# Kernel optimization log

Hardware: AMD Instinct MI355X
Metric: run time of the kernel (lower is better)

Reference implementation:

```python
"""Two consecutive layers of a conditioned hybrid decoder trunk with parallel head groups (Hymba-style).

Each layer: adaLN-modulated pre-RMSNorm -> ONE combined input projection whose columns are split among
four token-mixer head groups (short gated conv, stick-breaking attention, MoBA block-sparse attention with
QK-norm + rotary, Conformer convolution module) -> concatenation -> ONE output projection -> gated residual;
then adaLN-modulated pre-RMSNorm -> squared-ReLU MLP -> gated residual. All mixers are causal.

Inputs:
  x          (BATCH, SEQ, D_MODEL) float32   residual stream
  c          (BATCH, D_MODEL)      float32   per-sequence conditioning vector
  positions  (BATCH, SEQ)          int32     absolute positions (rotary)
  per-layer parameters stacked on a leading DEPTH axis
Output:
  (BATCH, SEQ, D_MODEL)
"""
import math
import jax, jax.numpy as jnp
from jax import lax

D_MODEL = 1024
BATCH = 8
SEQ = 8192
DEPTH = 2

N_MIXERS = 4
GROUP_WIDTH = D_MODEL // N_MIXERS
MIX_WIDTH = N_MIXERS * GROUP_WIDTH
HEAD_DIM = 64
N_HEADS = GROUP_WIDTH // HEAD_DIM
IN_WIDTH = 11 * GROUP_WIDTH
SHORT_CONV_WIDTH = 3
CONFORMER_CONV_WIDTH = 31
SB_Q_BLOCK = 128
MOBA_BLOCK = 256
MOBA_TOPK = 3
MOBA_Q_CHUNK = 64
ROPE_THETA = 10000.0
D_FF = 4 * D_MODEL
EPS = 1e-6


def rms_norm(x, g):
    xf = x.astype(jnp.float32)
    y = xf * lax.rsqrt(jnp.mean(xf * xf, axis=-1, keepdims=True) + EPS)
    return (y * g.astype(jnp.float32)).astype(x.dtype)


def layer_norm(x, g, b):
    xf = x.astype(jnp.float32)
    mu = jnp.mean(xf, axis=-1, keepdims=True)
    var = jnp.mean(jnp.square(xf - mu), axis=-1, keepdims=True)
    y = (xf - mu) * lax.rsqrt(var + EPS)
    return (y * g.astype(jnp.float32) + b.astype(jnp.float32)).astype(x.dtype)


def causal_depthwise_conv(x, w):
    k = w.shape[0]
    ch = x.shape[-1]
    return lax.conv_general_dilated(
        x, w.astype(x.dtype)[:, None, :], window_strides=(1,), padding=[(k - 1, 0)],
        dimension_numbers=('NWC', 'WIO', 'NWC'), feature_group_count=ch)


def to_heads(t):
    b, s, _ = t.shape
    return t.reshape(b, s, N_HEADS, HEAD_DIM).transpose(0, 2, 1, 3)


def from_heads(t):
    b, h, s, d = t.shape
    return t.transpose(0, 2, 1, 3).reshape(b, s, h * d)


def apply_rope(t, positions):
    half = HEAD_DIM // 2
    inv_freq = jnp.exp(-math.log(ROPE_THETA) * jnp.arange(half, dtype=jnp.float32) / half)
    ang = positions.astype(jnp.float32)[:, None, :, None] * inv_freq
    cos, sin = jnp.cos(ang), jnp.sin(ang)
    tf = t.astype(jnp.float32)
    t1, t2 = tf[..., :half], tf[..., half:]
    return jnp.concatenate([t1 * cos - t2 * sin, t2 * cos + t1 * sin], axis=-1).astype(t.dtype)


def stick_breaking_attention(q, k, v):
    b, h, s, d = q.shape
    nq = s // SB_Q_BLOCK
    scale = 1.0 / math.sqrt(d)
    q_blocks = q.reshape(b, h, nq, SB_Q_BLOCK, d).transpose(2, 0, 1, 3, 4)
    starts = jnp.arange(nq, dtype=jnp.int32) * SB_Q_BLOCK
    kf = k.astype(jnp.float32)
    vf = v.astype(jnp.float32)
    kpos = jnp.arange(s, dtype=jnp.int32)

    def block(args):
        qi, start = args
        z = jnp.einsum('bhqd,bhkd->bhqk', qi.astype(jnp.float32), kf) * scale
        qpos = start + jnp.arange(SB_Q_BLOCK, dtype=jnp.int32)
        mask = kpos[None, :] < qpos[:, None]
        log_1mb = jnp.where(mask, jax.nn.log_sigmoid(-z), 0.0)
        suffix = lax.cumsum(log_1mb, axis=3, reverse=True) - log_1mb
        a = jnp.where(mask, jnp.exp(jax.nn.log_sigmoid(z) + suffix), 0.0)
        return jnp.einsum('bhqk,bhkd->bhqd', a, vf)

    out = lax.map(block, (q_blocks, starts))
    return out.transpose(1, 2, 0, 3, 4).reshape(b, h, s, d).astype(q.dtype)


def moba_attention(q, k, v):
    b, h, s, d = q.shape
    nb = -(-s // MOBA_BLOCK)
    pad = nb * MOBA_BLOCK - s
    kp = jnp.pad(k, ((0, 0), (0, 0), (0, pad), (0, 0)))
    vp = jnp.pad(v, ((0, 0), (0, 0), (0, pad), (0, 0)))
    k_blocks = kp.reshape(b, h, nb, MOBA_BLOCK, d)
    v_blocks = vp.reshape(b, h, nb, MOBA_BLOCK, d)
    k_mean = jnp.mean(k_blocks.astype(jnp.float32), axis=3)
    topk = min(MOBA_TOPK, nb)
    scale = 1.0 / math.sqrt(d)
    nq = s // MOBA_Q_CHUNK
    q_chunks = q.reshape(b, h, nq, MOBA_Q_CHUNK, d).transpose(2, 0, 1, 3, 4)
    starts = jnp.arange(nq, dtype=jnp.int32) * MOBA_Q_CHUNK
    bidx = jnp.arange(b)[:, None, None, None]
    hidx = jnp.arange(h)[None, :, None, None]
    block_ids = jnp.arange(nb, dtype=jnp.int32)

    def chunk(args):
        qi, start = args
        qf = qi.astype(jnp.float32)
        own = start // MOBA_BLOCK
        gate = jnp.einsum('bhqd,bhnd->bhqn', qf, k_mean)
        gate = jnp.where(block_ids < own, gate, -jnp.inf)
        _, idx = lax.top_k(gate, topk)
        sel_valid = jnp.arange(topk, dtype=jnp.int32) < own
        kg = k_blocks[bidx, hidx, idx].astype(jnp.float32)
        vg = v_blocks[bidx, hidx, idx].astype(jnp.float32)
        s_sel = jnp.einsum('bhqd,bhqnkd->bhqnk', qf, kg) * scale
        s_sel = jnp.where(sel_valid[:, None], s_sel, -jnp.inf)
        s_sel = s_sel.reshape(b, h, MOBA_Q_CHUNK, topk * MOBA_BLOCK)
        k_own = lax.dynamic_slice_in_dim(kp, own * MOBA_BLOCK, MOBA_BLOCK, axis=2).astype(jnp.float32)
        v_own = lax.dynamic_slice_in_dim(vp, own * MOBA_BLOCK, MOBA_BLOCK, axis=2).astype(jnp.float32)
        s_own = jnp.einsum('bhqd,bhkd->bhqk', qf, k_own) * scale
        qpos = start + jnp.arange(MOBA_Q_CHUNK, dtype=jnp.int32)
        kpos = own * MOBA_BLOCK + jnp.arange(MOBA_BLOCK, dtype=jnp.int32)
        s_own = jnp.where(kpos[None, :] <= qpos[:, None], s_own, -jnp.inf)
        p = jax.nn.softmax(jnp.concatenate([s_sel, s_own], axis=-1), axis=-1)
        p_sel, p_own = p[..., :topk * MOBA_BLOCK], p[..., topk * MOBA_BLOCK:]
        vg = vg.reshape(b, h, MOBA_Q_CHUNK, topk * MOBA_BLOCK, d)
        return (jnp.einsum('bhqm,bhqmd->bhqd', p_sel, vg)
                + jnp.einsum('bhqk,bhkd->bhqd', p_own, v_own))

    out = lax.map(chunk, (q_chunks, starts))
    return out.transpose(1, 2, 0, 3, 4).reshape(b, h, s, d).astype(q.dtype)


def qk_norm(t, g):
    return rms_norm(t, g)


def hybrid_layer(x, c_act, positions, w_ada, b_ada, g_norm1, w_in, w_sconv, w_cconv, b_cconv,
                 g_cln, b_cln, g_q, g_k, w_out, g_norm2, w_mlp1, w_mlp2):
    G = GROUP_WIDTH
    mod = (c_act @ w_ada + b_ada)[:, None, :]
    shift1, scale1, gate1, shift2, scale2, gate2 = jnp.split(mod, 6, axis=-1)

    hcur = rms_norm(x, g_norm1) * (1.0 + scale1) + shift1
    proj = hcur @ w_in
    sc_b, sc_c, sc_h = proj[..., 0:G], proj[..., G:2 * G], proj[..., 2 * G:3 * G]
    sb_q, sb_k, sb_v = proj[..., 3 * G:4 * G], proj[..., 4 * G:5 * G], proj[..., 5 * G:6 * G]
    mb_q, mb_k, mb_v = proj[..., 6 * G:7 * G], proj[..., 7 * G:8 * G], proj[..., 8 * G:9 * G]
    cf_a, cf_g = proj[..., 9 * G:10 * G], proj[..., 10 * G:11 * G]

    y_a = sc_b * causal_depthwise_conv(sc_c * sc_h, w_sconv)
    y_b = from_heads(stick_breaking_attention(to_heads(sb_q), to_heads(sb_k), to_heads(sb_v)))
    q = apply_rope(qk_norm(to_heads(mb_q), g_q), positions)
    k = apply_rope(qk_norm(to_heads(mb_k), g_k), positions)
    y_c = from_heads(moba_attention(q, k, to_heads(mb_v)))
    u = cf_a * jax.nn.sigmoid(cf_g)
    u = causal_depthwise_conv(u, w_cconv) + b_cconv
    y_d = jax.nn.silu(layer_norm(u, g_cln, b_cln))

    mix = jnp.concatenate([y_a, y_b, y_c, y_d], axis=-1) @ w_out
    x = x + gate1 * mix

    h2 = rms_norm(x, g_norm2) * (1.0 + scale2) + shift2
    f = jnp.square(jax.nn.relu(h2 @ w_mlp1)) @ w_mlp2
    return x + gate2 * f


def setup_inputs(seed: int = 0) -> dict:
    key = jax.random.key(seed)
    ks = jax.random.split(key, 18)
    nrm = jax.random.normal
    f32 = jnp.float32
    G = GROUP_WIDTH
    x = nrm(ks[0], (BATCH, SEQ, D_MODEL), f32)
    c = nrm(ks[1], (BATCH, D_MODEL), f32)
    offsets = jax.random.randint(ks[2], (BATCH, 1), 0, 4096, dtype=jnp.int32)
    positions = (offsets + jnp.arange(SEQ, dtype=jnp.int32)[None, :]).astype(jnp.int32)
    w_ada = nrm(ks[3], (DEPTH, D_MODEL, 6 * D_MODEL), f32) * (0.5 * D_MODEL ** -0.5)
    b_ada = 0.02 * nrm(ks[4], (DEPTH, 6 * D_MODEL), f32)
    g_norm1 = 1.0 + 0.05 * nrm(ks[5], (DEPTH, D_MODEL), f32)
    w_in = nrm(ks[6], (DEPTH, D_MODEL, IN_WIDTH), f32) * D_MODEL ** -0.5
    w_sconv = nrm(ks[7], (DEPTH, SHORT_CONV_WIDTH, G), f32) * SHORT_CONV_WIDTH ** -0.5
    w_cconv = nrm(ks[8], (DEPTH, CONFORMER_CONV_WIDTH, G), f32) * CONFORMER_CONV_WIDTH ** -0.5
    b_cconv = 0.02 * nrm(ks[9], (DEPTH, G), f32)
    g_cln = 1.0 + 0.05 * nrm(ks[10], (DEPTH, G), f32)
    b_cln = 0.02 * nrm(ks[11], (DEPTH, G), f32)
    g_q = 1.0 + 0.05 * nrm(ks[12], (DEPTH, HEAD_DIM), f32)
    g_k = 1.0 + 0.05 * nrm(ks[13], (DEPTH, HEAD_DIM), f32)
    w_out = nrm(ks[14], (DEPTH, MIX_WIDTH, D_MODEL), f32) * MIX_WIDTH ** -0.5
    g_norm2 = 1.0 + 0.05 * nrm(ks[15], (DEPTH, D_MODEL), f32)
    w_mlp1 = nrm(ks[16], (DEPTH, D_MODEL, D_FF), f32) * D_MODEL ** -0.5
    w_mlp2 = nrm(ks[17], (DEPTH, D_FF, D_MODEL), f32) * D_FF ** -0.5
    return {'x': x, 'c': c, 'positions': positions, 'w_ada': w_ada, 'b_ada': b_ada,
            'g_norm1': g_norm1, 'w_in': w_in, 'w_sconv': w_sconv, 'w_cconv': w_cconv,
            'b_cconv': b_cconv, 'g_cln': g_cln, 'b_cln': b_cln, 'g_q': g_q, 'g_k': g_k,
            'w_out': w_out, 'g_norm2': g_norm2, 'w_mlp1': w_mlp1, 'w_mlp2': w_mlp2}


def reference(x, c, positions, w_ada, b_ada, g_norm1, w_in, w_sconv, w_cconv, b_cconv,
              g_cln, b_cln, g_q, g_k, w_out, g_norm2, w_mlp1, w_mlp2):
    c_act = jax.nn.silu(c)
    for l in range(DEPTH):
        x = hybrid_layer(x, c_act, positions, w_ada[l], b_ada[l], g_norm1[l], w_in[l],
                         w_sconv[l], w_cconv[l], b_cconv[l], g_cln[l], b_cln[l],
                         g_q[l], g_k[l], w_out[l], g_norm2[l], w_mlp1[l], w_mlp2[l])
    return x
```

## Files before the change

kernel.hip:

```cpp
#include <hip/hip_runtime.h>
#include <hip/hip_cooperative_groups.h>
#include <cstdio>
#include <cstdint>
namespace cg = cooperative_groups;
namespace pg8 {
#define PG8_LAS __attribute__((address_space(3)))
typedef unsigned short bf16_t;
typedef short bf16x8 __attribute__((ext_vector_type(8)));
typedef float f32x4 __attribute__((ext_vector_type(4)));
typedef unsigned u32x4 __attribute__((ext_vector_type(4)));
constexpr int BM = 256, BK = 64, HALF = 128, HTB = HALF * BK * 2  , STAGE_BYTES = 8 * HTB, NXCD = 8, WGM = 8;

__host__ __device__ __forceinline__ int lds_byte(int r, int c) { const int st = (r >> 4) * 2 + (c >> 5), rr = r & 15, cc = c & 31, ob = rr * 64 + cc * 2; return st * 1024 + (ob ^ (((ob >> 9) & 1) << 5)); }
__host__ __device__ __forceinline__ void stage_rc(int b, int& R, int& C) { const int st = b / 1024, sb = b % 1024, swz = sb ^ (((sb >> 9) & 1) << 5); R = (st >> 1) * 16 + swz / 64; C = (st & 1) * 32 + (swz % 64) / 2; }
__host__ __device__ __forceinline__ int perm32(int rho) { const int n = rho >> 4, i = rho & 15; return 8 * (i >> 2) + 4 * n + (i & 3); }

struct Unit { int pm, pn; };
struct Gemm { const bf16_t* A; const bf16_t* Bt; int M, N, K; };

struct StaticOrder {
    int nM, nN, nwg, G, c;
    __host__ __device__ void init(int M, int N, int G_, int c_) { nM = M / BM; nN = N / BM; nwg = nM * nN; G = G_; c = c_; }
    __host__ __device__ bool next(int i, Unit& u) const {
        const long L = (long)i * G + c; if (L >= nwg) return false;
// ... 155 lines not shown
            PG8_WAIT_L(8); PG8_BAR; PG8_WAIT_L(0); PG8_MMA(0, 0, At, B0); PG8_BAR; PG8_SCHED;
            PG8_LDB(B1, 0, 1); PG8_STAGE(PG8_SB(0, 0), b2, voffB);
            PG8_BAR; PG8_WAIT_L(0); PG8_MMA(0, 1, At, B1); PG8_BAR;
            PG8_LDA(At, 0, 1); PG8_STAGE(PG8_SA(0, 0), a2, voffA);
            PG8_BAR; PG8_WAIT_L(0); PG8_MMA(1, 0, At, B0); PG8_BAR; PG8_SCHED;
            PG8_STAGE(PG8_SB(0, 1), b2 + hstep, voffB);
            PG8_WAIT_V(6); PG8_BAR; PG8_MMA(1, 1, At, B1); PG8_BAR;
            PG8_LDB(B0, 1, 0); PG8_SCHED; PG8_LDA(At, 1, 0); PG8_STAGE(PG8_SA(0, 1), a2 + hstep, voffA);
            PG8_WAIT_L(8); PG8_BAR; PG8_WAIT_L(0); PG8_MMA(0, 0, At, B0); PG8_BAR; PG8_SCHED;
            PG8_LDB(B1, 1, 1); PG8_STAGE(PG8_SB(1, 0), b3, voffB);
            PG8_BAR; PG8_WAIT_L(0); PG8_MMA(0, 1, At, B1); PG8_BAR;
            PG8_LDA(At, 1, 1); PG8_STAGE(PG8_SA(1, 0), a3, voffA);
            PG8_BAR; PG8_WAIT_L(0); PG8_MMA(1, 0, At, B0); PG8_BAR; PG8_SCHED;
            PG8_STAGE(PG8_SB(1, 1), b3 + hstep, voffB);
            PG8_WAIT_V(6); PG8_BAR; PG8_MMA(1, 1, At, B1); PG8_BAR;
            }
        }
        if constexpr (ALIGN_EPI) { if (wr == 0) PG8_BAR; }
        if constexpr (!Epi::AFTER_DRAIN) { E(acc, cur, wr, wc, fr, fq); S.done(cur); }
        if (!has_next) break;
#pragma unroll
        for (int a = 0; a < 2; ++a)
#pragma unroll
            for (int b = 0; b < 2; ++b)
#pragma unroll
                for (int m = 0; m < 4; ++m)
#pragma unroll
                    for (int n = 0; n < 2; ++n) acc[a][b][m][n] = (f32x4){0.f, 0.f, 0.f, 0.f};
        cur = nxt; cA = nA; cB = nB; ++ui;
        if constexpr (ALIGN_EPI) { if (wr == 1) PG8_BAR; }
    }
    PG8_WAIT_V(0);
    if constexpr (!ALIGN_EPI) { if (wr == 0) PG8_BAR; }
    PG8_BAR;
    if constexpr (Epi::AFTER_DRAIN) { E.fused(acc, cur, wr, wc, fr, fq, lds, wid, lane); S.done(cur); }
#undef PG8_SA
#undef PG8_SB
#undef PG8_STAGE
#undef PG8_LDA
#undef PG8_LDB
#undef PG8_MMA
#undef PG8_WAIT_V
#undef PG8_WAIT_L
#undef PG8_BAR
#undef PG8_SCHED
}
}

constexpr int NB = 8, SEQ = 8192, DM = 1024, MTOK = NB * SEQ, INW = 2816, FF = 4096, NWAVES = 8;
constexpr size_t MiB = 1u << 20;
constexpr size_t WS_MOD = 0, WS_KMEAN = 512 * 1024;
constexpr size_t WS_WIN = 2 * MiB, WS_WOUT = 14 * MiB, WS_W1 = 18 * MiB, WS_W2 = 34 * MiB;
constexpr size_t WS_VTSB = 50 * MiB, WS_VTMB = 82 * MiB;
constexpr size_t WS_XN = 128 * MiB, WS_Y = 256 * MiB, WS_PROJ = 384 * MiB, WS_END = 896 * MiB;
constexpr int LDS_BYTES = 135168;
constexpr int N_PHASES = 17;

typedef unsigned short bf16;
typedef short bf16x8 __attribute__((ext_vector_type(8)));
typedef float f32x4 __attribute__((ext_vector_type(4)));
typedef float f32x2 __attribute__((ext_vector_type(2)));
typedef float f32x16 __attribute__((ext_vector_type(16)));
typedef unsigned u32x4 __attribute__((ext_vector_type(4)));
typedef unsigned u32x2 __attribute__((ext_vector_type(2)));
typedef __bf16 bf16x2_t __attribute__((ext_vector_type(2)));
#define LAS __attribute__((address_space(3)))
__device__ __forceinline__ unsigned pk2(float lo, float hi) { f32x2 v = {lo, hi}; bf16x2_t b = __builtin_convertvector(v, bf16x2_t); return __builtin_bit_cast(unsigned, b); }
__device__ __forceinline__ float bflo(unsigned w) { return __uint_as_float(w << 16); }
__device__ __forceinline__ float bfhi(unsigned w) { return __uint_as_float(w & 0xffff0000u); }
__device__ __forceinline__ void unpack8(const u32x4 w, float (&f)[8]) {
    f[0] = bflo(w.x); f[1] = bfhi(w.x); f[2] = bflo(w.y); f[3] = bfhi(w.y); f[4] = bflo(w.z); f[5] = bfhi(w.z); f[6] = bflo(w.w); f[7] = bfhi(w.w); }
__device__ __forceinline__ u32x4 pack8(const float (&f)[8]) { u32x4 w; w.x = pk2(f[0], f[1]); w.y = pk2(f[2], f[3]); w.z = pk2(f[4], f[5]); w.w = pk2(f[6], f[7]); return w; }
__device__ __forceinline__ float wave_sum(float v) {
#pragma unroll
    for (int o = 1; o < 64; o <<= 1) v += __shfl_xor(v, o);
    return v;
}
__device__ __forceinline__ float ex2(float x) { return __builtin_amdgcn_exp2f(x); }
__device__ __forceinline__ float lg2(float x) { return __builtin_amdgcn_logf(x); }

struct Args { const float* in[18]; float* out; unsigned char* ws; int ph_lo, ph_hi; };

__device__ __forceinline__ void p0_transpose_item(const float* W, int K, int N, bf16* WT, LAS float* scr, int item, int lane) {
    const int nblk = N / 32, kb = item / nblk, nb = item % nblk, k0 = 64 * kb, n0 = 32 * nb;
#pragma unroll 8
    for (int i = 0; i < 32; ++i) { const int kk = 2 * i + (lane >> 5); scr[kk * 33 + (lane & 31)] = W[(size_t)(k0 + kk) * N + n0 + (lane & 31)]; }
    asm volatile("s_waitcnt lgkmcnt(0)" ::: "memory");
    const int c = lane & 7;
#pragma unroll
    for (int j = 0; j < 4; ++j) { const int n = (lane >> 3) + 8 * j; const LAS float* s = scr + (8 * c) * 33 + n;
        u32x4 o; o.x = pk2(s[0 * 33], s[1 * 33]); o.y = pk2(s[2 * 33], s[3 * 33]); o.z = pk2(s[4 * 33], s[5 * 33]); o.w = pk2(s[6 * 33], s[7 * 33]);
        *(u32x4*)(WT + (size_t)(n0 + n) * K + k0 + 8 * c) = o; }
    asm volatile("s_waitcnt lgkmcnt(0)" ::: "memory");
}

__device__ __forceinline__ void p0_prologue(const Args& a, unsigned char* lds, int tid, int lane, int wave, int bx, int G) {
    {
        float* cact = (float*)lds;
        float* red = (float*)(lds + 32768);
        const float* c = a.in[1]; const float* w_ada = a.in[3]; const float* b_ada = a.in[4];
        float* mod = (float*)(a.ws + WS_MOD);
        if (bx < 192) { for (int i = tid; i < 8192; i += 512) { const float v = c[i]; cact[i] = v / (1.f + __expf(-v)); } }
        __syncthreads();
        for (int it = bx; it < 192; it += G) {
            const int l = it / 96, cgp = it % 96;
            const float* W = w_ada + (size_t)l * 1024 * 6144 + cgp * 64 + lane;
            float acc[8];
#pragma unroll
            for (int b = 0; b < 8; ++b) acc[b] = 0.f;
// ... 151 lines not shown
            for (int e = 0; e < 8; ++e) ss += v[e] * v[e];
            ss += __shfl_xor(ss, 1); ss += __shfl_xor(ss, 2); ss += __shfl_xor(ss, 4);
            const float rstd = rsqrtf(ss * (1.f / 64.f) + 1e-6f);
            float o[8];
#pragma unroll
            for (int e = 0; e < 8; ++e) { const float y = v[e] * rstd * (which ? gkv[e] : gqv[e]); const float pt = __shfl_xor(y, 4); const f32x2 c = cs[tk * 32 + ((8 * j + e) & 31)];
                o[e] = (j < 4) ? (y * c.x - pt * c.y) : (y * c.x + pt * c.y); }
            if (which == 0) {
#pragma unroll
                for (int e = 0; e < 8; ++e) o[e] *= C2;
            } else {
#pragma unroll
                for (int e = 0; e < 8; ++e) ksum[e] += o[e];
            }
            *(u32x4*)ptr = pack8(o);
        }
        __syncthreads();
    }
#pragma unroll
    for (int e = 0; e < 8; ++e) atomicAdd(&kacc[h * 64 + 8 * j + e], ksum[e]);
    __syncthreads();
    if (tid < 256) kmean[((size_t)(b * 4 + (tid >> 6)) * 32 + n) * 64 + (tid & 63)] = kacc[tid] * (1.f / 256.f);
    __syncthreads();
}

#define MFMA32(a, b, c) __builtin_amdgcn_mfma_f32_32x32x16_bf16((a), (b), (c), 0, 0, 0)
__device__ __forceinline__ int kperm(int rho) { return (rho & 19) | ((rho & 4) << 1) | ((rho & 8) >> 1); }
__device__ __forceinline__ constexpr int kidx(int r, int hi) { return (r & 7) + 8 * hi + 16 * (r >> 3); }
__device__ __forceinline__ constexpr int crow(int r, int hi) { return (r & 3) + 8 * (r >> 2) + 4 * hi; }
constexpr float NEG = -1e30f;

__device__ __forceinline__ void load_k(bf16x8 (&kf)[4], const bf16* Kb, int key0, int lane) {
    const bf16* p = Kb + (size_t)(key0 + kperm(lane & 31)) * INW + (lane >> 5) * 8;
#pragma unroll
    for (int kk = 0; kk < 4; ++kk) kf[kk] = *(const bf16x8*)(p + 16 * kk);
}
__device__ __forceinline__ void load_v(bf16x8 (&vf)[4], const bf16* VTb, int key0, int lane) {
    const bf16* p = VTb + (size_t)(lane & 31) * SEQ + key0 + 8 * (lane >> 5);
    vf[0] = *(const bf16x8*)p; vf[1] = *(const bf16x8*)(p + 16); vf[2] = *(const bf16x8*)(p + 32 * SEQ); vf[3] = *(const bf16x8*)(p + 32 * SEQ + 16);
}
__device__ __forceinline__ void load_q(bf16x8 (&qf)[4], const bf16* Qrow0, int lane) {
    const bf16* p = Qrow0 + (size_t)(lane & 31) * INW + 8 * (lane >> 5);
#pragma unroll
    for (int kk = 0; kk < 4; ++kk) qf[kk] = *(const bf16x8*)(p + 16 * kk);
}
__device__ __forceinline__ void pv_acc(f32x16 (&o)[2], const bf16x8 (&vf)[4], const float (&a)[16]) {
    u32x4 w0, w1;
    w0.x = pk2(a[0], a[1]); w0.y = pk2(a[2], a[3]); w0.z = pk2(a[4], a[5]); w0.w = pk2(a[6], a[7]);
    w1.x = pk2(a[8], a[9]); w1.y = pk2(a[10], a[11]); w1.z = pk2(a[12], a[13]); w1.w = pk2(a[14], a[15]);
    const bf16x8 p0 = __builtin_bit_cast(bf16x8, w0), p1 = __builtin_bit_cast(bf16x8, w1);
    o[0] = MFMA32(vf[0], p0, o[0]); o[0] = MFMA32(vf[1], p1, o[0]);
    o[1] = MFMA32(vf[2], p0, o[1]); o[1] = MFMA32(vf[3], p1, o[1]);
}
__device__ __forceinline__ void store_o(bf16* Yb, const f32x16 (&o)[2], float sc, int lane) {
    bf16* p = Yb + (size_t)(lane & 31) * DM + 4 * (lane >> 5);
#pragma unroll
    for (int dh = 0; dh < 2; ++dh)
#pragma unroll
        for (int g4 = 0; g4 < 4; ++g4) { u32x2 w; w.x = pk2(o[dh][4 * g4] * sc, o[dh][4 * g4 + 1] * sc); w.y = pk2(o[dh][4 * g4 + 2] * sc, o[dh][4 * g4 + 3] * sc); *(u32x2*)(p + dh * 32 + 8 * g4) = w; }
}

constexpr float SBSC = 0.125f * 1.4426950408889634f, SBTH = -160.f;
template <bool DIAG> __device__ __forceinline__ void sb_qt(const bf16x8 (&kf)[4], const bf16x8 (&vf)[4], const bf16x8 (&qf)[4], f32x16 (&o)[2], float& carry, int ql, int hi) {
    f32x16 s = {};
#pragma unroll
    for (int kk = 0; kk < 4; ++kk) s = MFMA32(kf[kk], qf[kk], s);
    float L[16], zl[16];
    float lo = 0.f, up = 0.f;
#pragma unroll
    for (int r = 0; r < 16; ++r) { const float z = s[r] * SBSC; const float e = ex2(-fabsf(z)); const float sp = fmaxf(z, 0.f) + lg2(1.f + e);
        const bool valid = !DIAG || (kidx(r, hi) < ql);
        L[r] = valid ? -sp : 0.f; zl[r] = valid ? (z - sp) : -INFINITY;
        if (r < 8) lo += L[r]; else up += L[r]; }
    const float plo = __shfl_xor(lo, 32), pup = __shfl_xor(up, 32);
    const float offU = hi ? carry : carry + pup;
    const float offL = hi ? (carry + up + pup) : (carry + pup + up + plo);
    carry += (lo + plo) + (up + pup);
    float a[16];
    float run = offU;
#pragma unroll
    for (int r = 15; r >= 8; --r) { a[r] = ex2(zl[r] + run); run += L[r]; }
    run = offL;
#pragma unroll
    for (int r = 7; r >= 0; --r) { a[r] = ex2(zl[r] + run); run += L[r]; }
    pv_acc(o, vf, a);
}
__device__ __forceinline__ void sb_item(const bf16* proj, const bf16* vt, bf16* Y, int bh, int chunk, int lane) {
    const int b = bh >> 2, h = bh & 3, hi = lane >> 5, ql = lane & 31, qstart = chunk * 64;
    const bf16* Qb = proj + (size_t)b * SEQ * INW + 768 + h * 64;
    const bf16* Kb = proj + (size_t)b * SEQ * INW + 1024 + h * 64;
    const bf16* VTb = vt + (size_t)bh * 64 * SEQ;
    bf16x8 q0[4], q1[4]; load_q(q0, Qb + (size_t)qstart * INW, lane); load_q(q1, Qb + (size_t)(qstart + 32) * INW, lane);
    f32x16 o0[2] = {}, o1[2] = {}; float c0 = 0.f, c1 = 0.f;
    bf16x8 kf[4], vf[4];
    load_k(kf, Kb, qstart + 32, lane); load_v(vf, VTb, qstart + 32, lane);
    sb_qt<true>(kf, vf, q1, o1, c1, ql, hi);
    load_k(kf, Kb, qstart, lane); load_v(vf, VTb, qstart, lane);
    sb_qt<true>(kf, vf, q0, o0, c0, ql, hi); sb_qt<false>(kf, vf, q1, o1, c1, ql, hi);
    for (int key0 = qstart - 32; key0 >= 0; key0 -= 32) {
        if (__all((c0 < SBTH) && (c1 < SBTH))) break;
        load_k(kf, Kb, key0, lane); load_v(vf, VTb, key0, lane);
        sb_qt<false>(kf, vf, q0, o0, c0, ql, hi); sb_qt<false>(kf, vf, q1, o1, c1, ql, hi);
    }
    bf16* Yb = Y + (size_t)(b * SEQ + qstart) * DM + 256 + h * 64;
    store_o(Yb, o0, 1.f, lane); store_o(Yb + (size_t)32 * DM, o1, 1.f, lane);
}

template <int MODE  > __device__ __forceinline__ void mb_qt(const bf16x8 (&kf)[4], const bf16x8 (&vf)[4], const bf16x8 (&qf)[4], f32x16 (&o)[2], float& mref, float& lsum, bool sel, int ql, int hi) {
    f32x16 s = {};
#pragma unroll
    for (int kk = 0; kk < 4; ++kk) s = MFMA32(kf[kk], qf[kk], s);
    if (MODE == 2) {
#pragma unroll
        for (int r = 0; r < 16; ++r) if (kidx(r, hi) > ql) s[r] = NEG;
    }
    float tm = s[0];
#pragma unroll
    for (int r = 1; r < 16; ++r) tm = fmaxf(tm, s[r]);
    tm = fmaxf(tm, __shfl_xor(tm, 32));
    tm = sel ? tm : NEG;
    if (__any(tm > mref + 16.f)) { const float mn = fmaxf(mref, tm), al = ex2(mref - mn); lsum *= al; o[0] *= al; o[1] *= al; mref = mn; }
    const float me = sel ? mref : INFINITY;
    float p[16];
#pragma unroll
    for (int r = 0; r < 16; ++r) { p[r] = ex2(s[r] - me); lsum += p[r]; }
    pv_acc(o, vf, p);
}
__device__ __forceinline__ unsigned topk_mask(const float* km, const bf16x8 (&qf)[4], int own, int lane) {
    const int hi = lane >> 5;
    f32x16 g = {};
#pragma unroll
    for (int kk = 0; kk < 4; ++kk) { const float* kp = km + (lane & 31) * 64 + 16 * kk + 8 * hi; const f32x4 x0 = *(const f32x4*)kp, x1 = *(const f32x4*)(kp + 4);
        u32x4 wh; wh.x = pk2(x0.x, x0.y); wh.y = pk2(x0.z, x0.w); wh.z = pk2(x1.x, x1.y); wh.w = pk2(x1.z, x1.w);
        u32x4 wl; wl.x = pk2(x0.x - bflo(wh.x), x0.y - bfhi(wh.x)); wl.y = pk2(x0.z - bflo(wh.y), x0.w - bfhi(wh.y)); wl.z = pk2(x1.x - bflo(wh.z), x1.y - bfhi(wh.z)); wl.w = pk2(x1.z - bflo(wh.w), x1.w - bfhi(wh.w));
        g = MFMA32(__builtin_bit_cast(bf16x8, wh), qf[kk], g); g = MFMA32(__builtin_bit_cast(bf16x8, wl), qf[kk], g); }
    float gv[16];
#pragma unroll
    for (int r = 0; r < 16; ++r) gv[r] = (crow(r, hi) < own) ? g[r] : NEG;
    unsigned mask = 0u;
#pragma unroll
    for (int round = 0; round < 3; ++round) {
        float bm = gv[0]; int bi = crow(0, hi);
#pragma unroll
        for (int r = 1; r < 16; ++r) if (gv[r] > bm) { bm = gv[r]; bi = crow(r, hi); }
        const float pm = __shfl_xor(bm, 32); const int pi = __shfl_xor(bi, 32);
        const bool takep = (pm > bm) || (pm == bm && pi < bi);
        const float cm = takep ? pm : bm; const int ci = takep ? pi : bi;
        if (cm > -1e29f) mask |= 1u << ci;
#pragma unroll
        for (int r = 0; r < 16; ++r) if (crow(r, hi) == ci) gv[r] = NEG;
    }
    return mask;
}
__device__ __forceinline__ void moba_item(const bf16* proj, const bf16* vt, const float* kmean, bf16* Y, int bh, int chunk, int lane) {
    const int b = bh >> 2, h = bh & 3, hi = lane >> 5, ql = lane & 31, qstart = chunk * 64, own = chunk >> 2;
    const bf16* Qb = proj + (size_t)b * SEQ * INW + 1536 + h * 64;
    const bf16* Kb = proj + (size_t)b * SEQ * INW + 1792 + h * 64;
    const bf16* VTb = vt + (size_t)bh * 64 * SEQ;
    bf16x8 q0[4], q1[4]; load_q(q0, Qb + (size_t)qstart * INW, lane); load_q(q1, Qb + (size_t)(qstart + 32) * INW, lane);
    unsigned m0 = 0u, m1 = 0u;
    if (own > 0) { m0 = topk_mask(kmean + (size_t)bh * 32 * 64, q0, own, lane); m1 = topk_mask(kmean + (size_t)bh * 32 * 64, q1, own, lane); }
    f32x16 o0[2] = {}, o1[2] = {}; float mr0 = NEG, mr1 = NEG, l0 = 0.f, l1 = 0.f;
    bf16x8 kA[4], vA[4];
    load_k(kA, Kb, qstart, lane); load_v(vA, VTb, qstart, lane);
    mb_qt<2>(kA, vA, q0, o0, mr0, l0, true, ql, hi); mb_qt<1>(kA, vA, q1, o1, mr1, l1, true, ql, hi);
    load_k(kA, Kb, qstart + 32, lane); load_v(vA, VTb, qstart + 32, lane);
    mb_qt<2>(kA, vA, q1, o1, mr1, l1, true, ql, hi);
    for (int key0 = own * 256; key0 < qstart; key0 += 32) {
        load_k(kA, Kb, key0, lane); load_v(vA, VTb, key0, lane);
        mb_qt<1>(kA, vA, q0, o0, mr0, l0, true, ql, hi); mb_qt<1>(kA, vA, q1, o1, mr1, l1, true, ql, hi);
    }
    for (int n = 0; n < own; ++n) {
        const bool s0 = (m0 >> n) & 1u, s1 = (m1 >> n) & 1u;
        const bool a0 = __any(s0), a1 = __any(s1);
        if (!(a0 || a1)) continue;
        const int kb0 = n * 256;
        for (int t = 0; t < 8; ++t) {
            load_k(kA, Kb, kb0 + 32 * t, lane); load_v(vA, VTb, kb0 + 32 * t, lane);
            if (a0) mb_qt<1>(kA, vA, q0, o0, mr0, l0, s0, ql, hi);
            if (a1) mb_qt<1>(kA, vA, q1, o1, mr1, l1, s1, ql, hi);
        }
    }
    l0 += __shfl_xor(l0, 32); l1 += __shfl_xor(l1, 32);
    bf16* Yb = Y + (size_t)(b * SEQ + qstart) * DM + 512 + h * 64;
    store_o(Yb, o0, 1.f / l0, lane); store_o(Yb + (size_t)32 * DM, o1, 1.f / l1, lane);
}

__global__ void __launch_bounds__(NWAVES * 64, 2) hybrid_fwd(Args a) {
    extern __shared__ __attribute__((aligned(16))) unsigned char lds[];
    cg::grid_group grid = cg::this_grid();
    const int G = gridDim.x, bx = blockIdx.x;
    const int wave0 = __builtin_amdgcn_readfirstlane((int)threadIdx.x >> 6);
#define PHASE_IDS int lane = (int)__builtin_amdgcn_mbcnt_hi(~0u, __builtin_amdgcn_mbcnt_lo(~0u, 0u)); asm volatile("" : "+v"(lane)); const int wave = wave0; const int tid = wave * 64 + lane; const int gw = bx * NWAVES + wave; (void)tid; (void)gw;
    const int vcu = (G % 8 == 0) ? (bx % 8) * (G / 8) + bx / 8 : bx;
    const int NGW = G * NWAVES;
    unsigned char* ws = a.ws;
    float* mod = (float*)(ws + WS_MOD);
    float* kmean = (float*)(ws + WS_KMEAN);
    bf16* XN = (bf16*)(ws + WS_XN); bf16* Yb = (bf16*)(ws + WS_Y); bf16* PROJ = (bf16*)(ws + WS_PROJ); bf16* HB = (bf16*)(ws + WS_PROJ);
    bf16* VTSB = (bf16*)(ws + WS_VTSB); bf16* VTMB = (bf16*)(ws + WS_VTMB);
    const int lo = a.ph_lo, hi_ = a.ph_hi;
#define IN(k) (lo <= (k) && (k) < hi_)
#define SEAM(k) do { if (IN(k) && IN((k) + 1)) grid.sync(); } while (0)

#ifndef NO_P0
    if (IN(0)) { PHASE_IDS p0_prologue(a, lds, tid, lane, wave, bx, G); }
#endif
    SEAM(0);
    for (int l = 0; l < 2; ++l) {
        const int pb = 1 + 8 * l;
        const float* mod_l = mod + (size_t)l * 8 * 6144;
        const float* xin = (l == 0) ? a.in[0] : a.out;
        if (IN(pb + 0)) { PHASE_IDS norm_phase(xin, XN, a.in[5] + l * DM, mod_l, 0, gw, NGW, lane); }
        SEAM(pb + 0);
        if (IN(pb + 1)) { PHASE_IDS
            pg8::Gemm g{XN, (const bf16*)(ws + WS_WIN) + (size_t)l * INW * DM, MTOK, INW, DM}; pg8::StaticOrder S; S.init(MTOK, INW, G, bx);
            pg8::EpiProj E{PROJ, INW, VTSB, VTMB};
#ifndef NO_G1
            pg8::gemm_phase<pg8::EpiProj, pg8::StaticOrder, true, true>((PG8_LAS unsigned char*)lds, g, S, E, tid);
#endif
        }
        SEAM(pb + 1);
        if (IN(pb + 2)) { PHASE_IDS
#ifndef NO_PREP
            for (int it = bx; it < 256; it += G) prep_item(PROJ, (const int*)a.in[2], a.in[12] + l * 64, a.in[13] + l * 64, kmean, lds, it, tid);
#endif
#ifndef NO_CF
            for (int it = bx; it < MTOK / 32; it += G) cf_item(PROJ, Yb, a.in[8] + l * 31 * 256, a.in[9] + l * 256, a.in[10] + l * 256, a.in[11] + l * 256, lds, it, tid, lane, wave);
#endif
#ifndef NO_SC
            for (int it = bx; it < MTOK / 64; it += G) sc_item(PROJ, Yb, a.in[7] + l * 3 * 256, it, tid);
#endif
#ifndef NO_SB
            for (int it = vcu * NWAVES + wave; it < 32 * 128; it += NGW) sb_item(PROJ, VTSB, Yb, it >> 7, it & 127, lane);
#endif
        }
        SEAM(pb + 2);
        if (IN(pb + 3)) { PHASE_IDS
#ifndef NO_MOBA
            for (int pi = vcu * NWAVES + wave; pi < 32 * 64; pi += NGW) { const int bh = pi >> 6, i = pi & 63;
                moba_item(PROJ, VTMB, kmean, Yb, bh, 127 - i, lane); moba_item(PROJ, VTMB, kmean, Yb, bh, i, lane); }
#endif
        }
        SEAM(pb + 3);
        if (IN(pb + 4)) { PHASE_IDS
            pg8::Gemm g{Yb, (const bf16*)(ws + WS_WOUT) + (size_t)l * DM * DM, MTOK, DM, DM}; pg8::StaticOrder S; S.init(MTOK, DM, G, bx);
            pg8::EpiRes E{xin, a.out, mod_l + 2 * 1024};
#ifndef NO_G2
            pg8::gemm_phase<pg8::EpiRes, pg8::StaticOrder, true, true>((PG8_LAS unsigned char*)lds, g, S, E, tid);
#endif
        }
        SEAM(pb + 4);
        if (IN(pb + 5)) { PHASE_IDS norm_phase(a.out, XN, a.in[15] + l * DM, mod_l, 3, gw, NGW, lane); }
        SEAM(pb + 5);
        if (IN(pb + 6)) { PHASE_IDS
            pg8::Gemm g{XN, (const bf16*)(ws + WS_W1) + (size_t)l * FF * DM, MTOK, FF, DM}; pg8::StaticOrder S; S.init(MTOK, FF, G, bx);
            pg8::EpiRelu2 E{HB, FF};
#ifndef NO_G3
            pg8::gemm_phase<pg8::EpiRelu2, pg8::StaticOrder, true, true>((PG8_LAS unsigned char*)lds, g, S, E, tid);
#endif
        }
        SEAM(pb + 6);
        if (IN(pb + 7)) { PHASE_IDS
            pg8::Gemm g{HB, (const bf16*)(ws + WS_W2) + (size_t)l * DM * FF, MTOK, DM, FF}; pg8::StaticOrder S; S.init(MTOK, DM, G, bx);
            pg8::EpiRes E{a.out, a.out, mod_l + 5 * 1024};
#ifndef NO_G4
            pg8::gemm_phase<pg8::EpiRes, pg8::StaticOrder, true, true>((PG8_LAS unsigned char*)lds, g, S, E, tid);
#endif
        }
        SEAM(pb + 7);
    }
#undef IN
#undef SEAM
}

#ifndef MK_PER_PHASE
#define MK_PER_PHASE 0
#endif
extern "C" void kernel_launch(void* const* d_in, const int* in_sizes, int n_in, void* d_out, int out_size, void* d_ws, size_t ws_size, hipStream_t stream) {
    static int grid = 0;
    if (grid == 0) {
        if (n_in != 18 || out_size != MTOK * DM || ws_size < WS_END) { fprintf(stderr, "kernel_launch: unexpected shapes (n_in %d out %d ws %zu)\n", n_in, out_size, ws_size); grid = -1; return; }
        int dev = 0, cus = 0, per_cu = 0;
        hipGetDevice(&dev); hipDeviceGetAttribute(&cus, hipDeviceAttributeMultiprocessorCount, dev);
        if (hipFuncSetAttribute((const void*)hybrid_fwd, hipFuncAttributeMaxDynamicSharedMemorySize, LDS_BYTES) != hipSuccess) { fprintf(stderr, "kernel_launch: hipFuncSetAttribute failed\n"); grid = -1; return; }
        if (hipOccupancyMaxActiveBlocksPerMultiprocessor(&per_cu, (const void*)hybrid_fwd, NWAVES * 64, LDS_BYTES) != hipSuccess || per_cu < 1) { fprintf(stderr, "kernel_launch: occupancy query says %d\n", per_cu); per_cu = 1; }
        (void)hipGetLastError();
        grid = cus * per_cu;
    }
    if (grid < 0) return;
    Args a{};
    for (int i = 0; i < 18; ++i) a.in[i] = (const float*)d_in[i];
    a.out = (float*)d_out; a.ws = (unsigned char*)d_ws;
#if MK_PER_PHASE
    for (int p = 0; p < N_PHASES; ++p) { a.ph_lo = p; a.ph_hi = p + 1; void* args[] = {&a};
        hipError_t e = hipLaunchCooperativeKernel((const void*)hybrid_fwd, dim3(grid), dim3(NWAVES * 64), args, LDS_BYTES, stream);
        if (e != hipSuccess) { fprintf(stderr, "cooperative launch failed (phase %d): %s (grid %d)\n", p, hipGetErrorString(e), grid); break; } }
#else
    a.ph_lo = 0; a.ph_hi = N_PHASES; void* args[] = {&a};
    hipError_t e = hipLaunchCooperativeKernel((const void*)hybrid_fwd, dim3(grid), dim3(NWAVES * 64), args, LDS_BYTES, stream);
    if (e != hipSuccess) fprintf(stderr, "cooperative launch failed: %s (grid %d)\n", hipGetErrorString(e), grid);
#endif
}
```

Measured before the change: 5.449 ms.

## Split MoBA into select/past-block/own-block phases and use 32-row stick-breaking tiles

MoBA attention is restructured into three grid phases. The first computes top-k block masks per query and builds per-key-block query lists. The second has each wave process one key block for a packed set of the queries that selected it, writing partial outputs and (max, sum) statistics. The third computes the own-block causal part and merges the partials with log-sum-exp weights. This replaces the per-chunk scan over all past blocks, which was load-imbalanced, with balanced gather-based work, at the cost of two extra grid syncs and extra workspace traffic. Stick-breaking items are also shrunk to one 32-query tile each for finer work granularity, and the phase-range checks are compiled out in the single-launch build.

```diff
diff --git a/kernel.hip b/kernel.hip
--- a/kernel.hip
+++ b/kernel.hip
@@ -231,9 +231,11 @@
 constexpr size_t WS_MOD = 0, WS_KMEAN = 512 * 1024;
 constexpr size_t WS_WIN = 2 * MiB, WS_WOUT = 14 * MiB, WS_W1 = 18 * MiB, WS_W2 = 34 * MiB;
 constexpr size_t WS_VTSB = 50 * MiB, WS_VTMB = 82 * MiB;
-constexpr size_t WS_XN = 128 * MiB, WS_Y = 256 * MiB, WS_PROJ = 384 * MiB, WS_END = 896 * MiB;
+constexpr size_t WS_XN = 128 * MiB, WS_Y = 256 * MiB, WS_PROJ = 384 * MiB;
+constexpr size_t WS_POUT = WS_XN;
+constexpr size_t WS_PML = 896 * MiB, WS_QM = 904 * MiB, WS_SQ = 906 * MiB, WS_END = 908 * MiB;
 constexpr int LDS_BYTES = 135168;
-constexpr int N_PHASES = 17;
+constexpr int N_PHASES = 21;
 
 typedef unsigned short bf16;
 typedef short bf16x8 __attribute__((ext_vector_type(8)));
@@ -491,13 +493,13 @@
     o[0] = MFMA32(vf[0], p0, o[0]); o[0] = MFMA32(vf[1], p1, o[0]);
     o[1] = MFMA32(vf[2], p0, o[1]); o[1] = MFMA32(vf[3], p1, o[1]);
 }
-__device__ __forceinline__ void store_o(bf16* Yb, const f32x16 (&o)[2], float sc, int lane) {
-    bf16* p = Yb + (size_t)(lane & 31) * DM + 4 * (lane >> 5);
+__device__ __forceinline__ void store_o_p(bf16* p, const f32x16 (&o)[2], float sc) {
 #pragma unroll
     for (int dh = 0; dh < 2; ++dh)
 #pragma unroll
         for (int g4 = 0; g4 < 4; ++g4) { u32x2 w; w.x = pk2(o[dh][4 * g4] * sc, o[dh][4 * g4 + 1] * sc); w.y = pk2(o[dh][4 * g4 + 2] * sc, o[dh][4 * g4 + 3] * sc); *(u32x2*)(p + dh * 32 + 8 * g4) = w; }
 }
+__device__ __forceinline__ void store_o(bf16* Yb, const f32x16 (&o)[2], float sc, int lane) { store_o_p(Yb + (size_t)(lane & 31) * DM + 4 * (lane >> 5), o, sc); }
 
 constexpr float SBSC = 0.125f * 1.4426950408889634f, SBTH = -160.f;
 template <bool DIAG> __device__ __forceinline__ void sb_qt(const bf16x8 (&kf)[4], const bf16x8 (&vf)[4], const bf16x8 (&qf)[4], f32x16 (&o)[2], float& carry, int ql, int hi) {
@@ -524,25 +526,22 @@
     for (int r = 7; r >= 0; --r) { a[r] = ex2(zl[r] + run); run += L[r]; }
     pv_acc(o, vf, a);
 }
-__device__ __forceinline__ void sb_item(const bf16* proj, const bf16* vt, bf16* Y, int bh, int chunk, int lane) {
-    const int b = bh >> 2, h = bh & 3, hi = lane >> 5, ql = lane & 31, qstart = chunk * 64;
+__device__ __forceinline__ void sb_item(const bf16* proj, const bf16* vt, bf16* Y, int bh, int qt, int lane) {
+    const int b = bh >> 2, h = bh & 3, hi = lane >> 5, ql = lane & 31, q0r = qt * 32;
     const bf16* Qb = proj + (size_t)b * SEQ * INW + 768 + h * 64;
     const bf16* Kb = proj + (size_t)b * SEQ * INW + 1024 + h * 64;
     const bf16* VTb = vt + (size_t)bh * 64 * SEQ;
-    bf16x8 q0[4], q1[4]; load_q(q0, Qb + (size_t)qstart * INW, lane); load_q(q1, Qb + (size_t)(qstart + 32) * INW, lane);
-    f32x16 o0[2] = {}, o1[2] = {}; float c0 = 0.f, c1 = 0.f;
+    bf16x8 q[4]; load_q(q, Qb + (size_t)q0r * INW, lane);
+    f32x16 o[2] = {}; float c = 0.f;
     bf16x8 kf[4], vf[4];
-    load_k(kf, Kb, qstart + 32, lane); load_v(vf, VTb, qstart + 32, lane);
-    sb_qt<true>(kf, vf, q1, o1, c1, ql, hi);
-    load_k(kf, Kb, qstart, lane); load_v(vf, VTb, qstart, lane);
-    sb_qt<true>(kf, vf, q0, o0, c0, ql, hi); sb_qt<false>(kf, vf, q1, o1, c1, ql, hi);
-    for (int key0 = qstart - 32; key0 >= 0; key0 -= 32) {
-        if (__all((c0 < SBTH) && (c1 < SBTH))) break;
+    load_k(kf, Kb, q0r, lane); load_v(vf, VTb, q0r, lane);
+    sb_qt<true>(kf, vf, q, o, c, ql, hi);
+    for (int key0 = q0r - 32; key0 >= 0; key0 -= 32) {
+        if (__all(c < SBTH)) break;
         load_k(kf, Kb, key0, lane); load_v(vf, VTb, key0, lane);
-        sb_qt<false>(kf, vf, q0, o0, c0, ql, hi); sb_qt<false>(kf, vf, q1, o1, c1, ql, hi);
-    }
-    bf16* Yb = Y + (size_t)(b * SEQ + qstart) * DM + 256 + h * 64;
-    store_o(Yb, o0, 1.f, lane); store_o(Yb + (size_t)32 * DM, o1, 1.f, lane);
+        sb_qt<false>(kf, vf, q, o, c, ql, hi);
+    }
+    store_o(Y + (size_t)(b * SEQ + q0r) * DM + 256 + h * 64, o, 1.f, lane);
 }
 
 template <int MODE  > __device__ __forceinline__ void mb_qt(const bf16x8 (&kf)[4], const bf16x8 (&vf)[4], const bf16x8 (&qf)[4], f32x16 (&o)[2], float& mref, float& lsum, bool sel, int ql, int hi) {
@@ -591,40 +590,107 @@
     }
     return mask;
 }
-__device__ __forceinline__ void moba_item(const bf16* proj, const bf16* vt, const float* kmean, bf16* Y, int bh, int chunk, int lane) {
-    const int b = bh >> 2, h = bh & 3, hi = lane >> 5, ql = lane & 31, qstart = chunk * 64, own = chunk >> 2;
+__device__ __forceinline__ void moba_select(const bf16* proj, const float* kmean, unsigned* QM, unsigned long long* SQ, int bh, int chunk, int lane) {
+    const int b = bh >> 2, h = bh & 3, qstart = chunk * 64, own = chunk >> 2;
+    const bf16* Qb = proj + (size_t)b * SEQ * INW + 1536 + h * 64;
+    unsigned m0 = 0u, m1 = 0u;
+    if (own > 0) { bf16x8 q0[4], q1[4]; load_q(q0, Qb + (size_t)qstart * INW, lane); load_q(q1, Qb + (size_t)(qstart + 32) * INW, lane);
+        m0 = topk_mask(kmean + (size_t)bh * 32 * 64, q0, own, lane); m1 = topk_mask(kmean + (size_t)bh * 32 * 64, q1, own, lane); }
+    if (lane < 32) { QM[(size_t)bh * SEQ + qstart + lane] = m0; QM[(size_t)bh * SEQ + qstart + 32 + lane] = m1; }
+    unsigned long long mine = 0ull;
+#pragma unroll
+    for (int n = 0; n < 32; ++n) { const unsigned long long b0 = __ballot((m0 >> n) & 1u) & 0xffffffffull, b1 = __ballot((m1 >> n) & 1u) & 0xffffffffull; const unsigned long long v = b0 | (b1 << 32); if (lane == n) mine = v; }
+    if (lane < 32) SQ[((size_t)bh * 128 + chunk) * 32 + lane] = mine;
+}
+__device__ __forceinline__ int select_nth(unsigned long long m, int r) {
+    int pos = 0; unsigned w = (unsigned)m; int c = __popc(w);
+    if (r >= c) { r -= c; w = (unsigned)(m >> 32); pos = 32; }
+    c = __popc(w & 0xffffu); if (r >= c) { r -= c; w >>= 16; pos += 16; }
+    c = __popc(w & 0xffu); if (r >= c) { r -= c; w >>= 8; pos += 8; }
+    c = __popc(w & 0xfu); if (r >= c) { r -= c; w >>= 4; pos += 4; }
+    c = __popc(w & 3u); if (r >= c) { r -= c; w >>= 2; pos += 2; }
+    if (r >= (int)(w & 1u)) pos += 1;
+    return pos;
+}
+__device__ __forceinline__ void moba_past(const bf16* proj, const bf16* vt, const unsigned* QM, const unsigned long long* SQ, bf16* POUT, f32x2* PML, int bh, int w, int lane) {
+    const int b = bh >> 2, h = bh & 3, hi = lane >> 5, ql = lane & 31;
     const bf16* Qb = proj + (size_t)b * SEQ * INW + 1536 + h * 64;
     const bf16* Kb = proj + (size_t)b * SEQ * INW + 1792 + h * 64;
     const bf16* VTb = vt + (size_t)bh * 64 * SEQ;
-    bf16x8 q0[4], q1[4]; load_q(q0, Qb + (size_t)qstart * INW, lane); load_q(q1, Qb + (size_t)(qstart + 32) * INW, lane);
-    unsigned m0 = 0u, m1 = 0u;
-    if (own > 0) { m0 = topk_mask(kmean + (size_t)bh * 32 * 64, q0, own, lane); m1 = topk_mask(kmean + (size_t)bh * 32 * 64, q1, own, lane); }
-    f32x16 o0[2] = {}, o1[2] = {}; float mr0 = NEG, mr1 = NEG, l0 = 0.f, l1 = 0.f;
-    bf16x8 kA[4], vA[4];
-    load_k(kA, Kb, qstart, lane); load_v(vA, VTb, qstart, lane);
-    mb_qt<2>(kA, vA, q0, o0, mr0, l0, true, ql, hi); mb_qt<1>(kA, vA, q1, o1, mr1, l1, true, ql, hi);
-    load_k(kA, Kb, qstart + 32, lane); load_v(vA, VTb, qstart + 32, lane);
-    mb_qt<2>(kA, vA, q1, o1, mr1, l1, true, ql, hi);
-    for (int key0 = own * 256; key0 < qstart; key0 += 32) {
-        load_k(kA, Kb, key0, lane); load_v(vA, VTb, key0, lane);
-        mb_qt<1>(kA, vA, q0, o0, mr0, l0, true, ql, hi); mb_qt<1>(kA, vA, q1, o1, mr1, l1, true, ql, hi);
-    }
-    for (int n = 0; n < own; ++n) {
-        const bool s0 = (m0 >> n) & 1u, s1 = (m1 >> n) & 1u;
-        const bool a0 = __any(s0), a1 = __any(s1);
-        if (!(a0 || a1)) continue;
-        const int kb0 = n * 256;
-        for (int t = 0; t < 8; ++t) {
-            load_k(kA, Kb, kb0 + 32 * t, lane); load_v(vA, VTb, kb0 + 32 * t, lane);
-            if (a0) mb_qt<1>(kA, vA, q0, o0, mr0, l0, s0, ql, hi);
-            if (a1) mb_qt<1>(kA, vA, q1, o1, mr1, l1, s1, ql, hi);
-        }
-    }
-    l0 += __shfl_xor(l0, 32); l1 += __shfl_xor(l1, 32);
-    bf16* Yb = Y + (size_t)(b * SEQ + qstart) * DM + 512 + h * 64;
-    store_o(Yb, o0, 1.f / l0, lane); store_o(Yb + (size_t)32 * DM, o1, 1.f / l1, lane);
-}
-
+    const unsigned long long* sq = SQ + (size_t)bh * 128 * 32;
+    int gbase = 0;
+    for (int n = 0; n < 31; ++n) {
+        const int c0 = 2 * lane;
+        const unsigned long long m0 = (c0 >= 4 * (n + 1)) ? sq[c0 * 32 + n] : 0ull;
+        const unsigned long long m1 = (c0 + 1 >= 4 * (n + 1)) ? sq[(c0 + 1) * 32 + n] : 0ull;
+        const int cA = __popcll(m0), tot = cA + __popcll(m1);
+        int incl = tot;
+#pragma unroll
+        for (int o = 1; o < 64; o <<= 1) { const int t = __shfl_up(incl, o); if (lane >= o) incl += t; }
+        const int ex = incl - tot, T = __builtin_amdgcn_readlane(incl, 63);
+        const int ntile = (T + 31) >> 5;
+        for (int k = (w - gbase) & 63; k < ntile; k += 64) {
+            const int p = 32 * k + ql;
+            unsigned long long cand = __ballot(tot > 0 && ex < 32 * k + 32 && ex + tot > 32 * k);
+            int qidx = (n + 1) * 256;
+            while (cand) {
+                const int j = __ffsll((long long)cand) - 1; cand &= cand - 1ull;
+                const int exj = __builtin_amdgcn_readlane(ex, j), totj = __builtin_amdgcn_readlane(tot, j), cAj = __builtin_amdgcn_readlane(cA, j);
+                const unsigned m0lo = __builtin_amdgcn_readlane((unsigned)m0, j), m0hi = __builtin_amdgcn_readlane((unsigned)(m0 >> 32), j);
+                const unsigned m1lo = __builtin_amdgcn_readlane((unsigned)m1, j), m1hi = __builtin_amdgcn_readlane((unsigned)(m1 >> 32), j);
+                if (p >= exj && p < exj + totj) { int r = p - exj; unsigned long long mm = ((unsigned long long)m0hi << 32) | m0lo; int ch = 2 * j;
+                    if (r >= cAj) { r -= cAj; mm = ((unsigned long long)m1hi << 32) | m1lo; ch += 1; }
+                    qidx = ch * 64 + select_nth(mm, r); }
+            }
+            const bool valid = p < T;
+            bf16x8 q[4];
+            { const bf16* qp = Qb + (size_t)qidx * INW + 8 * hi;
+#pragma unroll
+              for (int kk = 0; kk < 4; ++kk) q[kk] = *(const bf16x8*)(qp + 16 * kk); }
+            f32x16 o[2] = {}; float mref = NEG, lsum = 0.f;
+            bf16x8 kf[4], vf[4];
+            for (int t = 0; t < 8; ++t) { load_k(kf, Kb, n * 256 + 32 * t, lane); load_v(vf, VTb, n * 256 + 32 * t, lane); mb_qt<1>(kf, vf, q, o, mref, lsum, true, ql, hi); }
+            lsum += __shfl_xor(lsum, 32);
+            if (valid) { const unsigned qm = QM[(size_t)bh * SEQ + qidx]; const int slot = __popc(qm & ((1u << n) - 1u));
+                const size_t pi = ((size_t)bh * SEQ + qidx) * 3 + slot;
+                store_o_p(POUT + pi * 64 + 4 * hi, o, 1.f / lsum);
+                if (hi == 0) PML[pi] = (f32x2){mref, lsum}; }
+        }
+        gbase += ntile;
+    }
+}
+__device__ __forceinline__ void moba_own(const bf16* proj, const bf16* vt, const bf16* POUT, const f32x2* PML, bf16* Y, int bh, int qt, int lane) {
+    const int b = bh >> 2, h = bh & 3, hi = lane >> 5, ql = lane & 31, q0r = qt * 32, own = qt >> 3;
+    const bf16* Qb = proj + (size_t)b * SEQ * INW + 1536 + h * 64;
+    const bf16* Kb = proj + (size_t)b * SEQ * INW + 1792 + h * 64;
+    const bf16* VTb = vt + (size_t)bh * 64 * SEQ;
+    bf16x8 q[4]; load_q(q, Qb + (size_t)q0r * INW, lane);
+    f32x16 o[2] = {}; float mref = NEG, lsum = 0.f;
+    bf16x8 kf[4], vf[4];
+    load_k(kf, Kb, q0r, lane); load_v(vf, VTb, q0r, lane);
+    mb_qt<2>(kf, vf, q, o, mref, lsum, true, ql, hi);
+    for (int key0 = own * 256; key0 < q0r; key0 += 32) { load_k(kf, Kb, key0, lane); load_v(vf, VTb, key0, lane); mb_qt<1>(kf, vf, q, o, mref, lsum, true, ql, hi); }
+    lsum += __shfl_xor(lsum, 32);
+    const int ns = own < 3 ? own : 3;
+    const size_t pi = ((size_t)bh * SEQ + q0r + ql) * 3;
+    f32x2 ml[3]; float M = mref;
+#pragma unroll
+    for (int s = 0; s < 3; ++s) { ml[s] = (f32x2){NEG, 0.f}; if (s < ns) { ml[s] = PML[pi + s]; M = fmaxf(M, ml[s].x); } }
+    const float wown = ex2(mref - M); float den = lsum * wown;
+    o[0] *= wown; o[1] *= wown;
+#pragma unroll
+    for (int s = 0; s < 3; ++s) if (s < ns) { const float wsl = ml[s].y * ex2(ml[s].x - M); den += wsl; const bf16* ps = POUT + (pi + s) * 64 + 4 * hi;
+#pragma unroll
+        for (int dh = 0; dh < 2; ++dh)
+#pragma unroll
+            for (int g4 = 0; g4 < 4; ++g4) { const u32x2 v = *(const u32x2*)(ps + dh * 32 + 8 * g4);
+                o[dh][4 * g4] += wsl * bflo(v.x); o[dh][4 * g4 + 1] += wsl * bfhi(v.x); o[dh][4 * g4 + 2] += wsl * bflo(v.y); o[dh][4 * g4 + 3] += wsl * bfhi(v.y); } }
+    store_o(Y + (size_t)(b * SEQ + q0r) * DM + 512 + h * 64, o, 1.f / den, lane);
+}
+
+#ifndef MK_PER_PHASE
+#define MK_PER_PHASE 0
+#endif
 __global__ void __launch_bounds__(NWAVES * 64, 2) hybrid_fwd(Args a) {
     extern __shared__ __attribute__((aligned(16))) unsigned char lds[];
     cg::grid_group grid = cg::this_grid();
@@ -638,16 +704,22 @@
     float* kmean = (float*)(ws + WS_KMEAN);
     bf16* XN = (bf16*)(ws + WS_XN); bf16* Yb = (bf16*)(ws + WS_Y); bf16* PROJ = (bf16*)(ws + WS_PROJ); bf16* HB = (bf16*)(ws + WS_PROJ);
     bf16* VTSB = (bf16*)(ws + WS_VTSB); bf16* VTMB = (bf16*)(ws + WS_VTMB);
-    const int lo = a.ph_lo, hi_ = a.ph_hi;
+    bf16* POUT = (bf16*)(ws + WS_POUT); f32x2* PML = (f32x2*)(ws + WS_PML); unsigned* QM = (unsigned*)(ws + WS_QM); unsigned long long* SQ = (unsigned long long*)(ws + WS_SQ);
+    const int lo = a.ph_lo, hi_ = a.ph_hi; (void)lo; (void)hi_;
+#if MK_PER_PHASE
 #define IN(k) (lo <= (k) && (k) < hi_)
 #define SEAM(k) do { if (IN(k) && IN((k) + 1)) grid.sync(); } while (0)
+#else
+#define IN(k) true
+#define SEAM(k) grid.sync()
+#endif
 
 #ifndef NO_P0
     if (IN(0)) { PHASE_IDS p0_prologue(a, lds, tid, lane, wave, bx, G); }
 #endif
     SEAM(0);
     for (int l = 0; l < 2; ++l) {
-        const int pb = 1 + 8 * l;
+        const int pb = 1 + 10 * l;
         const float* mod_l = mod + (size_t)l * 8 * 6144;
         const float* xin = (l == 0) ? a.in[0] : a.out;
         if (IN(pb + 0)) { PHASE_IDS norm_phase(xin, XN, a.in[5] + l * DM, mod_l, 0, gw, NGW, lane); }
@@ -671,51 +743,59 @@
             for (int it = bx; it < MTOK / 64; it += G) sc_item(PROJ, Yb, a.in[7] + l * 3 * 256, it, tid);
 #endif
 #ifndef NO_SB
-            for (int it = vcu * NWAVES + wave; it < 32 * 128; it += NGW) sb_item(PROJ, VTSB, Yb, it >> 7, it & 127, lane);
+            for (int it = vcu * NWAVES + wave; it < 32 * 256; it += NGW) sb_item(PROJ, VTSB, Yb, it >> 8, it & 255, lane);
 #endif
         }
         SEAM(pb + 2);
         if (IN(pb + 3)) { PHASE_IDS
 #ifndef NO_MOBA
-            for (int pi = vcu * NWAVES + wave; pi < 32 * 64; pi += NGW) { const int bh = pi >> 6, i = pi & 63;
-                moba_item(PROJ, VTMB, kmean, Yb, bh, 127 - i, lane); moba_item(PROJ, VTMB, kmean, Yb, bh, i, lane); }
+            for (int it = vcu * NWAVES + wave; it < 32 * 128; it += NGW) moba_select(PROJ, kmean, QM, SQ, it >> 7, it & 127, lane);
 #endif
         }
         SEAM(pb + 3);
         if (IN(pb + 4)) { PHASE_IDS
+#ifndef NO_MOBA
+            for (int wi = vcu * NWAVES + wave; wi < 32 * 64; wi += NGW) moba_past(PROJ, VTMB, QM, SQ, POUT, PML, wi >> 6, wi & 63, lane);
+#endif
+        }
+        SEAM(pb + 4);
+        if (IN(pb + 5)) { PHASE_IDS
+#ifndef NO_MOBA
+            for (int it = vcu * NWAVES + wave; it < 32 * 256; it += NGW) moba_own(PROJ, VTMB, POUT, PML, Yb, it >> 8, it & 255, lane);
+#endif
+        }
+        SEAM(pb + 5);
+        if (IN(pb + 6)) { PHASE_IDS
             pg8::Gemm g{Yb, (const bf16*)(ws + WS_WOUT) + (size_t)l * DM * DM, MTOK, DM, DM}; pg8::StaticOrder S; S.init(MTOK, DM, G, bx);
             pg8::EpiRes E{xin, a.out, mod_l + 2 * 1024};
 #ifndef NO_G2
             pg8::gemm_phase<pg8::EpiRes, pg8::StaticOrder, true, true>((PG8_LAS unsigned char*)lds, g, S, E, tid);
 #endif
         }
-        SEAM(pb + 4);
-        if (IN(pb + 5)) { PHASE_IDS norm_phase(a.out, XN, a.in[15] + l * DM, mod_l, 3, gw, NGW, lane); }
-        SEAM(pb + 5);
-        if (IN(pb + 6)) { PHASE_IDS
+        SEAM(pb + 6);
+        if (IN(pb + 7)) { PHASE_IDS norm_phase(a.out, XN, a.in[15] + l * DM, mod_l, 3, gw, NGW, lane); }
+        SEAM(pb + 7);
+        if (IN(pb + 8)) { PHASE_IDS
             pg8::Gemm g{XN, (const bf16*)(ws + WS_W1) + (size_t)l * FF * DM, MTOK, FF, DM}; pg8::StaticOrder S; S.init(MTOK, FF, G, bx);
             pg8::EpiRelu2 E{HB, FF};
 #ifndef NO_G3
             pg8::gemm_phase<pg8::EpiRelu2, pg8::StaticOrder, true, true>((PG8_LAS unsigned char*)lds, g, S, E, tid);
 #endif
         }
-        SEAM(pb + 6);
-        if (IN(pb + 7)) { PHASE_IDS
+        SEAM(pb + 8);
+        if (IN(pb + 9)) { PHASE_IDS
             pg8::Gemm g{HB, (const bf16*)(ws + WS_W2) + (size_t)l * DM * FF, MTOK, DM, FF}; pg8::StaticOrder S; S.init(MTOK, DM, G, bx);
             pg8::EpiRes E{a.out, a.out, mod_l + 5 * 1024};
 #ifndef NO_G4
             pg8::gemm_phase<pg8::EpiRes, pg8::StaticOrder, true, true>((PG8_LAS unsigned char*)lds, g, S, E, tid);
 #endif
         }
-        SEAM(pb + 7);
+        SEAM(pb + 9);
     }
 #undef IN
 #undef SEAM
 }
 
-#ifndef MK_PER_PHASE
-#define MK_PER_PHASE 0
-#endif
 extern "C" void kernel_launch(void* const* d_in, const int* in_sizes, int n_in, void* d_out, int out_size, void* d_ws, size_t ws_size, hipStream_t stream) {
     static int grid = 0;
     if (grid == 0) {
```

New measurement: 5.132 ms. -5.8%, faster.
